# Optimization experiments

Measured on AMD Instinct MI355X. Metric: run time of the kernel, lower is better.

## Reference

```python
"""Hybrid bidirectional encoder trunk: 4 interleaved layers (HGRN2 -> 2-D neighbourhood attention -> MLA -> HGRN2).

Each layer: x += 0.5*SwiGLU(RMSNorm(x)); x += Mixer_(i mod 3)(RMSNorm(x)); x += 0.5*SwiGLU(RMSNorm(x)).
Input x: (BATCH, SEQ, D_MODEL) float32. Output: (BATCH, SEQ, D_MODEL).
"""
import jax, jax.numpy as jnp
from jax import lax
import numpy as np

D_MODEL = 1024
BATCH = 8
SEQ = 4096
DEPTH = 4

N_MIXERS = 3
GRID_W = 64
D_FF = 2816
NORM_EPS = 1e-6
HG_HEADS = 8
HG_DK = D_MODEL // HG_HEADS
HG_DV = D_MODEL // HG_HEADS
HG_CHUNK = 16
NA_HEADS = 16
NA_HEAD_DIM = D_MODEL // NA_HEADS
NA_WIN_R = 8
NA_WIN_C = 16
MLA_HEADS = 16
MLA_Q_LORA = 768
MLA_KV_LORA = 256
MLA_NOPE = 64
MLA_ROPE = 32
MLA_V = 64
ROPE_THETA = 10000.0
Q_BLOCK = 128
N_A = (DEPTH + 2) // 3
N_B = (DEPTH + 1) // 3
N_C = DEPTH // 3
NEG_INF = -1e30


def _rms_norm(x, g):
    xf = x.astype(jnp.float32)
    y = xf * lax.rsqrt(jnp.mean(xf * xf, axis=-1, keepdims=True) + NORM_EPS)
    return (y * g.astype(jnp.float32)).astype(x.dtype)


def _swiglu(x, w_gu, w_down):
    g, u = jnp.split(x @ w_gu, 2, axis=-1)
    return (jax.nn.silu(g) * u) @ w_down


def _rope(x, pos):
    half = x.shape[-1] // 2
    inv_freq = ROPE_THETA ** (-jnp.arange(half, dtype=jnp.float32) / half)
    ang = pos.astype(jnp.float32)[:, None] * inv_freq[None, :]
    cos = jnp.cos(ang)[:, None, :]
    sin = jnp.sin(ang)[:, None, :]
    xf = x.astype(jnp.float32)
    x1, x2 = xf[..., :half], xf[..., half:]
    return jnp.concatenate([x1 * cos - x2 * sin, x2 * cos + x1 * sin], axis=-1).astype(x.dtype)


def _gla_chunk_scan(q, k, v, logf):
    H, T, dk = q.shape
    dv = v.shape[-1]
    n = T // HG_CHUNK
    q = q.reshape(H, n, HG_CHUNK, dk)
    k = k.reshape(H, n, HG_CHUNK, dk)
    v = v.reshape(H, n, HG_CHUNK, dv)
    b = jnp.cumsum(logf.reshape(H, n, HG_CHUNK, dk), axis=2)
    tri = np.tril(np.ones((HG_CHUNK, HG_CHUNK), dtype=bool))[:, :, None]
    diff = b[:, :, :, None, :] - b[:, :, None, :, :]
    decay = jnp.where(tri, jnp.exp(jnp.where(tri, diff, 0.0)), 0.0)
    attn = jnp.einsum('hntd,hntsd,hnsd->hnts', q, decay, k)
    o_intra = jnp.einsum('hnts,hnsv->hntv', attn, v)
    b_last = b[:, :, -1, :]
    q_inter = q * jnp.exp(b)
    k_inter = k * jnp.exp(b_last[:, :, None, :] - b)
    chunk_kv = jnp.einsum('hncd,hncv->hndv', k_inter, v)

    def step(state, inp):
        q_c, dl, kv_c = inp
        o_c = jnp.einsum('hcd,hdv->hcv', q_c, state)
        state = jnp.exp(dl)[..., None] * state + kv_c
        return state, o_c

    s0 = jnp.zeros((H, dk, dv), q.dtype)
    _, o_inter = lax.scan(step, s0, (q_inter.transpose(1, 0, 2, 3), b_last.transpose(1, 0, 2), chunk_kv.transpose(1, 0, 2, 3)))
    o = o_intra + o_inter.transpose(1, 0, 2, 3)
    return o.reshape(H, T, dv)


def _hgrn2_mixer(h, w_in, g_norm, w_out, lb):
    B, T, _ = h.shape
    q, zf, zb, i, g = jnp.split(h @ w_in, 5, axis=-1)

    def to_heads(t, d):
        return t.reshape(B, T, HG_HEADS, d).transpose(0, 2, 1, 3).astype(jnp.float32)

    lbh = lb.astype(jnp.float32).reshape(HG_HEADS, 1, HG_DK)
    log_lb = jnp.log(lbh)
    log_1m_lb = jnp.log1p(-lbh)

    def forget(z):
        logf = jnp.logaddexp(log_lb, log_1m_lb + jax.nn.log_sigmoid(to_heads(z, HG_DK)))
        return 1.0 - jnp.exp(logf), logf

    k_f, logf_f = forget(zf)
    k_b, logf_b = forget(zb)
    qh = to_heads(q, HG_DK) * (HG_DK ** -0.5)
    vh = to_heads(i, HG_DV)

    def per_seq(a):
        q_s, kf_s, lf_s, kb_s, lbw_s, v_s = a
        fwd = _gla_chunk_scan(q_s, kf_s, v_s, lf_s)
        bwd = _gla_chunk_scan(q_s[:, ::-1], kb_s[:, ::-1], v_s[:, ::-1], lbw_s[:, ::-1])[:, ::-1]
        return fwd + bwd

    o = lax.map(per_seq, (qh, k_f, logf_f, k_b, logf_b, vh))
    o = o.transpose(0, 2, 1, 3)
    gh = g.reshape(B, T, HG_HEADS, HG_DV).astype(jnp.float32)
    o = _rms_norm(o, g_norm) * jax.nn.silu(gh)
    return o.reshape(B, T, D_MODEL).astype(h.dtype) @ w_out


def _na_mixer(h, w_in, q_norm, k_norm, rpb, w_out):
    B, T, _ = h.shape
    rows = T // GRID_W
    win_r = min(NA_WIN_R, rows)
    q, k, v = jnp.split(h @ w_in, 3, axis=-1)
    shp = (B, rows, GRID_W, NA_HEADS, NA_HEAD_DIM)
    q = _rms_norm(q.reshape(shp), q_norm)
    k = _rms_norm(k.reshape(shp), k_norm)
    v = v.reshape(shp)
    cols = np.arange(GRID_W)
    col_start = np.clip(cols - NA_WIN_C // 2, 0, GRID_W - NA_WIN_C)
    col_mask = (cols[None, :] >= col_start[:, None]) & (cols[None, :] < col_start[:, None] + NA_WIN_C)
    col_off = np.clip(cols[None, :] - cols[:, None] + NA_WIN_C - 1, 0, 2 * NA_WIN_C - 2)
    rpb_cols = rpb.astype(jnp.float32)[:, :, col_off]
    scale = NA_HEAD_DIM ** -0.5

    def attend_row(r):
        r0 = jnp.clip(r - win_r // 2, 0, rows - win_r)
        q_r = lax.dynamic_index_in_dim(q, r, axis=1, keepdims=False)
        k_blk = lax.dynamic_slice_in_dim(k, r0, win_r, axis=1)
        v_blk = lax.dynamic_slice_in_dim(v, r0, win_r, axis=1)
        s = jnp.einsum('bqhd,brkhd->bhqrk', q_r, k_blk).astype(jnp.float32) * scale
        row_off = r0 + jnp.arange(win_r) - r + NA_WIN_R - 1
        bias = jnp.take(rpb_cols, row_off, axis=1).transpose(0, 2, 1, 3)
        s = jnp.where(col_mask[:, None, :], s + bias, NEG_INF)
        p = jax.nn.softmax(s.reshape(B, NA_HEADS, GRID_W, win_r * GRID_W), axis=-1)
        p = p.reshape(B, NA_HEADS, GRID_W, win_r, GRID_W).astype(v.dtype)
        return jnp.einsum('bhqrk,brkhd->bqhd', p, v_blk)

    o = lax.map(attend_row, jnp.arange(rows))
    o = o.transpose(1, 0, 2, 3, 4).reshape(B, T, D_MODEL)
    return o @ w_out


def _dense_attention_blocks(q, k, v):
    B, T, H, dqk = q.shape
    n_blk = T // Q_BLOCK
    scale = dqk ** -0.5
    q_blocks = q.reshape(B, n_blk, Q_BLOCK, H, dqk).transpose(1, 0, 2, 3, 4)

    def attend(q_b):
        s = jnp.einsum('bqhd,bkhd->bhqk', q_b, k).astype(jnp.float32) * scale
        p = jax.nn.softmax(s, axis=-1).astype(v.dtype)
        return jnp.einsum('bhqk,bkhd->bqhd', p, v)

    o = lax.map(attend, q_blocks)
    return o.transpose(1, 0, 2, 3, 4).reshape(B, T, H * v.shape[-1])


def _mla_mixer(h, w_in, q_a_norm, w_uq, kv_a_norm, w_ukv, q_norm, k_norm, w_out):
    B, T, _ = h.shape
    c = h @ w_in
    c_q = c[..., :MLA_Q_LORA]
    c_kv = c[..., MLA_Q_LORA:MLA_Q_LORA + MLA_KV_LORA]
    k_rope = c[..., MLA_Q_LORA + MLA_KV_LORA:]
    q = (_rms_norm(c_q, q_a_norm) @ w_uq).reshape(B, T, MLA_HEADS, MLA_NOPE + MLA_ROPE)
    kv = (_rms_norm(c_kv, kv_a_norm) @ w_ukv).reshape(B, T, MLA_HEADS, MLA_NOPE + MLA_V)
    k_rope = jnp.broadcast_to(k_rope[:, :, None, :], (B, T, MLA_HEADS, MLA_ROPE))
    k = jnp.concatenate([kv[..., :MLA_NOPE], k_rope], axis=-1)
    v = kv[..., MLA_NOPE:]
    q = _rms_norm(q, q_norm)
    k = _rms_norm(k, k_norm)
    pos = jnp.arange(T)
    q = jnp.concatenate([q[..., :MLA_NOPE], _rope(q[..., MLA_NOPE:], pos)], axis=-1)
    k = jnp.concatenate([k[..., :MLA_NOPE], _rope(k[..., MLA_NOPE:], pos)], axis=-1)
    return _dense_attention_blocks(q, k, v) @ w_out


def setup_inputs(seed: int = 0) -> dict:
    key = jax.random.key(seed)
    ks = iter(jax.random.split(key, 32))

    def nrm(shape, scale):
        return jax.random.normal(next(ks), shape, jnp.float32) * scale

    def gain(shape):
        return 1.0 + nrm(shape, 0.02)

    D = D_MODEL
    qk_dim = MLA_NOPE + MLA_ROPE
    return {
        'x': nrm((BATCH, SEQ, D), 1.0),
        'ffn1_norm': gain((DEPTH, D)),
        'ffn1_w_gu': nrm((DEPTH, D, 2 * D_FF), D ** -0.5),
        'ffn1_w_down': nrm((DEPTH, D_FF, D), D_FF ** -0.5),
        'mix_norm': gain((DEPTH, D)),
        'ffn2_norm': gain((DEPTH, D)),
        'ffn2_w_gu': nrm((DEPTH, D, 2 * D_FF), D ** -0.5),
        'ffn2_w_down': nrm((DEPTH, D_FF, D), D_FF ** -0.5),
        'hg_lb_logits': nrm((DEPTH, HG_HEADS * HG_DK), 0.5),
        'hg_w_in': nrm((N_A, D, 5 * D), D ** -0.5),
        'hg_g_norm': gain((N_A, HG_DV)),
        'hg_w_out': nrm((N_A, D, D), D ** -0.5),
        'na_w_in': nrm((N_B, D, 3 * D), D ** -0.5),
        'na_q_norm': gain((N_B, NA_HEAD_DIM)),
        'na_k_norm': gain((N_B, NA_HEAD_DIM)),
        'na_rpb': nrm((N_B, NA_HEADS, 2 * NA_WIN_R - 1, 2 * NA_WIN_C - 1), 0.2),
        'na_w_out': nrm((N_B, D, D), D ** -0.5),
        'mla_w_in': nrm((N_C, D, MLA_Q_LORA + MLA_KV_LORA + MLA_ROPE), D ** -0.5),
        'mla_q_a_norm': gain((N_C, MLA_Q_LORA)),
        'mla_w_uq': nrm((N_C, MLA_Q_LORA, MLA_HEADS * qk_dim), MLA_Q_LORA ** -0.5),
        'mla_kv_a_norm': gain((N_C, MLA_KV_LORA)),
        'mla_w_ukv': nrm((N_C, MLA_KV_LORA, MLA_HEADS * (MLA_NOPE + MLA_V)), MLA_KV_LORA ** -0.5),
        'mla_q_norm': gain((N_C, qk_dim)),
        'mla_k_norm': gain((N_C, qk_dim)),
        'mla_w_out': nrm((N_C, MLA_HEADS * MLA_V, D), (MLA_HEADS * MLA_V) ** -0.5),
    }


def reference(x, ffn1_norm, ffn1_w_gu, ffn1_w_down, mix_norm, ffn2_norm, ffn2_w_gu, ffn2_w_down,
              hg_lb_logits, hg_w_in, hg_g_norm, hg_w_out,
              na_w_in, na_q_norm, na_k_norm, na_rpb, na_w_out,
              mla_w_in, mla_q_a_norm, mla_w_uq, mla_kv_a_norm, mla_w_ukv, mla_q_norm, mla_k_norm, mla_w_out):
    gam = jnp.cumsum(jax.nn.softmax(hg_lb_logits.astype(jnp.float32), axis=0), axis=0)
    lb_all = gam - gam[0:1]
    ia = ib = ic = 0
    for layer in range(DEPTH):
        x = x + 0.5 * _swiglu(_rms_norm(x, ffn1_norm[layer]), ffn1_w_gu[layer], ffn1_w_down[layer])
        h = _rms_norm(x, mix_norm[layer])
        kind = layer % N_MIXERS
        if kind == 0:
            y = _hgrn2_mixer(h, hg_w_in[ia], hg_g_norm[ia], hg_w_out[ia], lb_all[layer])
            ia += 1
        elif kind == 1:
            y = _na_mixer(h, na_w_in[ib], na_q_norm[ib], na_k_norm[ib], na_rpb[ib], na_w_out[ib])
            ib += 1
        else:
            y = _mla_mixer(h, mla_w_in[ic], mla_q_a_norm[ic], mla_w_uq[ic], mla_kv_a_norm[ic], mla_w_ukv[ic],
                           mla_q_norm[ic], mla_k_norm[ic], mla_w_out[ic])
            ic += 1
        x = x + y
        x = x + 0.5 * _swiglu(_rms_norm(x, ffn2_norm[layer]), ffn2_w_gu[layer], ffn2_w_down[layer])
    return x
```

## Files before the change

### kernel.hip

```cpp
#include <hip/hip_runtime.h>
#include <hip/hip_cooperative_groups.h>
#include <cstdio>
#include <cstdint>
namespace cg = cooperative_groups;

#ifndef MULTI_LAUNCH
#define MULTI_LAUNCH 0
#endif

typedef unsigned short u16;
typedef unsigned int u32;
using bf16x8 = __attribute__((ext_vector_type(8))) short;
using bf16x4 = __attribute__((ext_vector_type(4))) short;
using f32x4 = __attribute__((ext_vector_type(4))) float;
using u32x2 = __attribute__((ext_vector_type(2))) unsigned int;
using u32x4 = __attribute__((ext_vector_type(4))) unsigned int;

#define DI __device__ __forceinline__
#define MFMA32(a, b, c) __builtin_amdgcn_mfma_f32_16x16x32_bf16((a), (b), (c), 0, 0, 0)

constexpr int MTOK = 32768;
constexpr float EPS = 1e-6f;
constexpr float LOG2E = 1.4426950408889634f;

// ... 79 lines not shown
        int kl = kq + 4 * i;
        tile[kl * 65 + nl] = ok ? src[(size_t)(k0 + kl) * N + col] : 0.f;
      }
    }
    __syncthreads();
    {
      const int kp = (tid & 31) * 2, nq = tid >> 5;
#pragma unroll
      for (int i = 0; i < 8; ++i) {
        int n = nq + 8 * i;
        *(u32*)(dst + (size_t)(n0 + n) * K + k0 + kp) = pack2(tile[kp * 65 + n], tile[(kp + 1) * 65 + n]);
      }
    }
    __syncthreads();
  }
}

DI void cvt_layer(const Params& p, int layer, char* smem) {
  const int kind = layer % 3, mi = layer / 3;
  char* ws = p.ws;
  for (int task = 0; task < 8; ++task) {
    const float* src = nullptr; size_t off = 0; int K = 0, N = 0, Nd = 0, mode = 0;
    if (task == 0) { src = p.ffn1_w_gu + (size_t)layer * 1024 * 5632; off = OFF_WGU1; K = 1024; N = 5632; Nd = 5632; mode = 1; }
    else if (task == 1) { src = p.ffn1_w_down + (size_t)layer * 2816 * 1024; off = OFF_WDN1; K = 2816; N = 1024; Nd = 1024; }
    else if (task == 2) { src = p.ffn2_w_gu + (size_t)layer * 1024 * 5632; off = OFF_WGU2; K = 1024; N = 5632; Nd = 5632; mode = 1; }
    else if (task == 3) { src = p.ffn2_w_down + (size_t)layer * 2816 * 1024; off = OFF_WDN2; K = 2816; N = 1024; Nd = 1024; }
    else if (kind == 0) {
      if (task == 4) { src = p.hg_w_in + (size_t)mi * 1024 * 5120; off = OFF_WMIX; K = 1024; N = 5120; Nd = 5120; }
      else if (task == 5) { src = p.hg_w_out + (size_t)mi * 1024 * 1024; off = OFF_WMIX + 10485760; K = 1024; N = 1024; Nd = 1024; }
    } else if (kind == 1) {
      if (task == 4) { src = p.na_w_in + (size_t)mi * 1024 * 3072; off = OFF_WMIX; K = 1024; N = 3072; Nd = 3072; }
      else if (task == 5) { src = p.na_w_out + (size_t)mi * 1024 * 1024; off = OFF_WMIX + 6291456; K = 1024; N = 1024; Nd = 1024; }
    } else {
      if (task == 4) { src = p.mla_w_in + (size_t)mi * 1024 * 1056; off = OFF_WMIX; K = 1024; N = 1056; Nd = 1152; }
      else if (task == 5) { src = p.mla_w_uq + (size_t)mi * 768 * 1536; off = OFF_WMIX + 2359296; K = 768; N = 1536; Nd = 1536; }
      else if (task == 6) { src = p.mla_w_ukv + (size_t)mi * 256 * 2048; off = OFF_WMIX + 4718592; K = 256; N = 2048; Nd = 2048; }
      else if (task == 7) { src = p.mla_w_out + (size_t)mi * 1024 * 1024; off = OFF_WMIX + 5767168; K = 1024; N = 1024; Nd = 1024; }
    }
    if (src) cvt_tiles(src, (u16*)(ws + off), K, N, Nd, mode, smem);
  }
}

DI void norm_phase(const float* __restrict__ src, const float* __restrict__ gain, u16* __restrict__ dst, float* copy_dst, int rows) {
  const int lane = otid() & 63, wid = otid() >> 6;
  f32x4 g[4];
#pragma unroll
  for (int i = 0; i < 4; ++i) g[i] = *(const f32x4*)(gain + i * 256 + lane * 4);
  const int stride = gridDim.x * 4;
  for (int row = blockIdx.x * 4 + wid; row < rows; row += stride * 4) {
    f32x4 v[4][4];
#pragma unroll
    for (int j = 0; j < 4; ++j) {
      const int rj = row + j * stride;
      if (rj < rows) {
#pragma unroll
        for (int i = 0; i < 4; ++i) v[j][i] = *(const f32x4*)(src + (size_t)rj * 1024 + i * 256 + lane * 4);
      }
    }
#pragma unroll
    for (int j = 0; j < 4; ++j) {
      const int rj = row + j * stride;
      if (rj < rows) {
        float ss = 0.f;
#pragma unroll
        for (int i = 0; i < 4; ++i) ss += v[j][i][0] * v[j][i][0] + v[j][i][1] * v[j][i][1] + v[j][i][2] * v[j][i][2] + v[j][i][3] * v[j][i][3];
        ss = wave_sum(ss);
        const float rstd = rsqrtf(ss * (1.f / 1024.f) + EPS);
#pragma unroll
        for (int i = 0; i < 4; ++i) {
          f32x4 y = v[j][i] * rstd * g[i];
          *(u32x2*)(dst + (size_t)rj * 1024 + i * 256 + lane * 4) = pack4(y);
          if (copy_dst) *(f32x4*)(copy_dst + (size_t)rj * 1024 + i * 256 + lane * 4) = v[j][i];
        }
      }
    }
  }
}

#define GLDS16(gp, lp) __builtin_amdgcn_global_load_lds((const unsigned*)(gp), (unsigned*)(lp), 16, 0, 0)

constexpr int G_STAGE = 24576, G_WOFF = 16384, G_NS = 3, G_MT = 8;

template <class Epi>
DI void gemm_tile(const u16* __restrict__ A, int lda, const u16* __restrict__ W, int K, int m0, int n0, const Epi& epi, char* smem) {
  const int tid = otid(), lane = tid & 63, wid = tid >> 6;
  const int wm = wid >> 1, wn = wid & 1, fr = lane & 15, fq = lane >> 4;
  f32x4 acc[4][G_MT];
#pragma unroll
  for (int i = 0; i < 4; ++i)
#pragma unroll
    for (int j = 0; j < G_MT; ++j) acc[i][j] = zero4();
  const int lrow = tid >> 2, lc = (tid & 3) ^ ((tid >> 4) & 3);
  const u16* ga = A + (size_t)lrow * lda + lc * 8;
  const u16* gw = W + (size_t)lrow * K + lc * 8;
  char* sdst = smem + tid * 16;
  const int ro = (fq ^ (fr >> 2)) * 16;
  const char* sa_rd = smem + (wm * 128 + fr) * 64 + ro;
  const char* sw_rd = smem + G_WOFF + (wn * 64 + fr) * 64 + ro;
  const int nk = K >> 5;
  __builtin_amdgcn_s_barrier();
  asm volatile("" ::: "memory");
#pragma unroll
  for (int s = 0; s < 2; ++s) {
#pragma unroll
    for (int i = 0; i < 4; ++i) GLDS16(ga + (size_t)(64 * i) * lda + s * 32, sdst + s * G_STAGE + i * 4096);
#pragma unroll
    for (int i = 0; i < 2; ++i) GLDS16(gw + (size_t)(64 * i) * K + s * 32, sdst + s * G_STAGE + G_WOFF + i * 4096);
  }
  int slot = 0;
  for (int t = 0; t < nk; ++t) {
    if (t + 1 < nk) asm volatile("s_waitcnt vmcnt(6)" ::: "memory");
    else asm volatile("s_waitcnt vmcnt(0)" ::: "memory");
    __builtin_amdgcn_s_barrier();
    asm volatile("" ::: "memory");
    if (t + 2 < nk) {
      int is = slot + 2; if (is >= G_NS) is -= G_NS;
      const int k0 = (t + 2) << 5;
#pragma unroll
      for (int i = 0; i < 4; ++i) GLDS16(ga + (size_t)(64 * i) * lda + k0, sdst + is * G_STAGE + i * 4096);
#pragma unroll
      for (int i = 0; i < 2; ++i) GLDS16(gw + (size_t)(64 * i) * K + k0, sdst + is * G_STAGE + G_WOFF + i * 4096);
    }
    const int cur = slot * G_STAGE;
    bf16x8 af[G_MT], wf[4];
#pragma unroll
    for (int i = 0; i < 4; ++i) wf[i] = *(const bf16x8*)(sw_rd + cur + i * 1024);
#pragma unroll
    for (int i = 0; i < 4; ++i) af[i] = *(const bf16x8*)(sa_rd + cur + i * 1024);
    __builtin_amdgcn_sched_barrier(0);
    acc[0][0] = MFMA32(wf[0], af[0], acc[0][0]);
    __builtin_amdgcn_sched_barrier(0);
#pragma unroll
    for (int i = 4; i < G_MT; ++i) af[i] = *(const bf16x8*)(sa_rd + cur + i * 1024);
    __builtin_amdgcn_sched_barrier(0);
#pragma unroll
    for (int mt = 0; mt < 4; ++mt)
#pragma unroll
      for (int nt = 0; nt < 4; ++nt) if (mt + nt > 0) acc[nt][mt] = MFMA32(wf[nt], af[mt], acc[nt][mt]);
    __builtin_amdgcn_sched_barrier(0);
#pragma unroll
    for (int mt = 4; mt < G_MT; ++mt)
#pragma unroll
      for (int nt = 0; nt < 4; ++nt) acc[nt][mt] = MFMA32(wf[nt], af[mt], acc[nt][mt]);
    if (++slot == G_NS) slot = 0;
  }
  epi(acc, m0 + wm * 128, n0 + wn * 64, fr, fq);
}

template <class Epi>
DI void gemm_phase(const u16* A, int lda, const u16* W, int K, int Mrows, int Ncols, const Epi& epi, char* smem) {
  const int mtn = Mrows >> 8, ntn = Ncols >> 7;
  const int ntiles = mtn * ntn;
  constexpr int GM = 16;
  for (int tile = blockIdx.x; tile < ntiles; tile += gridDim.x) {
    const int group = tile / (GM * ntn), rem = tile % (GM * ntn);
    const int mt = group * GM + (rem % GM), nt = rem / GM;
    gemm_tile(A + (size_t)mt * 256 * lda, lda, W + (size_t)nt * 128 * K, K, mt * 256, nt * 128, epi, smem);
  }
  __syncthreads();
}

struct EpiSwiglu {
  u16* act;
  DI void operator()(f32x4 (&acc)[4][G_MT], int mb, int nb, int fr, int fq) const {
#pragma unroll
    for (int mt = 0; mt < G_MT; ++mt) {
      const int m = mb + mt * 16 + fr;
#pragma unroll
      for (int np = 0; np < 2; ++np) {
        const f32x4 g = acc[2 * np][mt], u = acc[2 * np + 1][mt];
        f32x4 r;
#pragma unroll
        for (int j = 0; j < 4; ++j) r[j] = siluf_(g[j]) * u[j];
        const int jc = (nb >> 1) + np * 16 + fq * 4;
        *(u32x2*)(act + (size_t)m * 2816 + jc) = pack4(r);
      }
    }
  }
};

struct EpiResid {
  float* X; float scale;
  DI void operator()(f32x4 (&acc)[4][G_MT], int mb, int nb, int fr, int fq) const {
#pragma unroll
    for (int mt = 0; mt < G_MT; ++mt) {
      const int m = mb + mt * 16 + fr;
#pragma unroll
      for (int nt = 0; nt < 4; ++nt) {
        f32x4* ptr = (f32x4*)(X + (size_t)m * 1024 + nb + nt * 16 + fq * 4);
        f32x4 v = *ptr;
        v += acc[nt][mt] * scale;
        *ptr = v;
      }
    }
  }
};

struct EpiStore {
  u16* out; int ldo; int nmax;
  DI void operator()(f32x4 (&acc)[4][G_MT], int mb, int nb, int fr, int fq) const {
#pragma unroll
    for (int mt = 0; mt < G_MT; ++mt) {
      const int m = mb + mt * 16 + fr;
#pragma unroll
      for (int nt = 0; nt < 4; ++nt) {
        const int n = nb + nt * 16 + fq * 4;
        if (n < nmax) *(u32x2*)(out + (size_t)m * ldo + n) = pack4(acc[nt][mt]);
      }
    }
  }
};

struct EpiHgIn {
  u16 *Q, *LFf, *LFb, *V, *G; const float* lb;
  DI void operator()(f32x4 (&acc)[4][G_MT], int mb, int nb, int fr, int fq) const {
    const int seg = nb >> 10, c0 = nb & 1023;
    u16* dst = seg == 0 ? Q : seg == 1 ? LFf : seg == 2 ? LFb : seg == 3 ? V : G;
#pragma unroll
    for (int mt = 0; mt < G_MT; ++mt) {
      const int m = mb + mt * 16 + fr;
#pragma unroll
      for (int nt = 0; nt < 4; ++nt) {
        const int c = c0 + nt * 16 + fq * 4;
        f32x4 a = acc[nt][mt], r;
        if (seg == 0) r = a * 0.08838834764831845f;
        else if (seg == 3) r = a;
        else if (seg == 4) {
#pragma unroll
          for (int j = 0; j < 4; ++j) r[j] = siluf_(a[j]);
        } else {
          const f32x4 l4 = *(const f32x4*)(lb + c);
#pragma unroll
          for (int j = 0; j < 4; ++j) {
            float z = fminf(fmaxf(a[j], -30.f), 30.f);
            float f = l4[j] + (1.f - l4[j]) * sigmoidf_(z);
            r[j] = __logf(f);
          }
        }
        *(u32x2*)(dst + (size_t)m * 1024 + c) = pack4(r);
      }
// ... 415 lines not shown
  const int lane = otid() & 63, wid = otid() >> 6;
  const int h = lane >> 2, sub = lane & 3;
  const float QS = 0.10206207261596577f * LOG2E;
  for (int m = blockIdx.x * 4 + wid; m < MTOK; m += gridDim.x * 4) {
    const int t = m & 4095;
    const f32x4 cs = *(const f32x4*)(RC + t * 16 + sub * 4), sn = *(const f32x4*)(RS + t * 16 + sub * 4);
#pragma unroll
    for (int which = 0; which < 2; ++which) {
      float nope[16]; f32x4 ra, rb;
      u16* dstp = (which == 0 ? Q : Kout) + (size_t)m * 1536 + h * 96;
      const float* gn = which == 0 ? gq : gk;
      if (which == 0) {
        const u32x4 w0 = *(const u32x4*)(dstp + sub * 16), w1 = *(const u32x4*)(dstp + sub * 16 + 8);
#pragma unroll
        for (int e = 0; e < 8; ++e) { nope[e] = bfget(w0, e); nope[8 + e] = bfget(w1, e); }
        const u32x2 a2 = *(const u32x2*)(dstp + 64 + sub * 4), b2 = *(const u32x2*)(dstp + 80 + sub * 4);
        ra[0] = bflo(a2[0]); ra[1] = bfhi(a2[0]); ra[2] = bflo(a2[1]); ra[3] = bfhi(a2[1]);
        rb[0] = bflo(b2[0]); rb[1] = bfhi(b2[0]); rb[2] = bflo(b2[1]); rb[3] = bfhi(b2[1]);
      } else {
        const u16* kp = KVRAW + (size_t)m * 2048 + h * 128 + sub * 16;
        const u32x4 w0 = *(const u32x4*)kp, w1 = *(const u32x4*)(kp + 8);
#pragma unroll
        for (int e = 0; e < 8; ++e) { nope[e] = bfget(w0, e); nope[8 + e] = bfget(w1, e); }
        ra = *(const f32x4*)(KROPE + (size_t)m * 32 + sub * 4);
        rb = *(const f32x4*)(KROPE + (size_t)m * 32 + 16 + sub * 4);
      }
      float ss = 0.f;
#pragma unroll
      for (int e = 0; e < 16; ++e) ss += nope[e] * nope[e];
#pragma unroll
      for (int e = 0; e < 4; ++e) ss += ra[e] * ra[e] + rb[e] * rb[e];
      ss += __shfl_xor(ss, 1); ss += __shfl_xor(ss, 2);
      const float rstd = rsqrtf(ss * (1.f / 96.f) + EPS) * (which == 0 ? QS : 1.f);
      u32x4 o0, o1;
#pragma unroll
      for (int e2 = 0; e2 < 4; ++e2) {
        o0[e2] = pack2(nope[2 * e2] * rstd * gn[sub * 16 + 2 * e2], nope[2 * e2 + 1] * rstd * gn[sub * 16 + 2 * e2 + 1]);
        o1[e2] = pack2(nope[8 + 2 * e2] * rstd * gn[sub * 16 + 8 + 2 * e2], nope[9 + 2 * e2] * rstd * gn[sub * 16 + 9 + 2 * e2]);
      }
      f32x4 oa, ob;
#pragma unroll
      for (int e = 0; e < 4; ++e) {
        const float a = ra[e] * rstd * gn[64 + sub * 4 + e], bq = rb[e] * rstd * gn[80 + sub * 4 + e];
        oa[e] = a * cs[e] - bq * sn[e];
        ob[e] = bq * cs[e] + a * sn[e];
      }
      *(u32x4*)(dstp + sub * 16) = o0; *(u32x4*)(dstp + sub * 16 + 8) = o1;
      *(u32x2*)(dstp + 64 + sub * 4) = pack4(oa); *(u32x2*)(dstp + 80 + sub * 4) = pack4(ob);
    }
  }
}

DI void mla_vt_phase(const u16* __restrict__ KVRAW, u16* __restrict__ VT, char* smem) {
  u16* tile = (u16*)smem;
  const int tid = otid();
  for (int item = blockIdx.x; item < 8192; item += gridDim.x) {
    const int tt = item & 63, bh = item >> 6, b = bh >> 4, h = bh & 15;
    {
      const int row = tid >> 2, part = tid & 3;
      const u16* src = KVRAW + ((size_t)b * 4096 + tt * 64 + row) * 2048 + h * 128 + 64 + part * 16;
      const u32x4 w0 = *(const u32x4*)src, w1 = *(const u32x4*)(src + 8);
      u32* d32 = (u32*)(tile + row * 66 + part * 16);
#pragma unroll
      for (int e = 0; e < 4; ++e) { d32[e] = w0[e]; d32[4 + e] = w1[e]; }
    }
    __syncthreads();
    {
      const int d = tid >> 2, tp = (tid & 3) * 16;
      u32x4 o0, o1;
#pragma unroll
      for (int e2 = 0; e2 < 4; ++e2) {
        o0[e2] = (u32)tile[(tp + 2 * e2) * 66 + d] | ((u32)tile[(tp + 2 * e2 + 1) * 66 + d] << 16);
        o1[e2] = (u32)tile[(tp + 8 + 2 * e2) * 66 + d] | ((u32)tile[(tp + 9 + 2 * e2) * 66 + d] << 16);
      }
      u16* dst = VT + ((size_t)(bh * 64 + d)) * 4096 + tt * 64 + tp;
      *(u32x4*)dst = o0; *(u32x4*)(dst + 8) = o1;
    }
    __syncthreads();
  }
}

constexpr int FA_KROW = 208, FA_VROW = 144, FA_KT = 64 * FA_KROW, FA_BUF = FA_KT + 64 * FA_VROW;
DI void mla_attn_item(const u16* __restrict__ Q, const u16* __restrict__ Kb, const u16* __restrict__ VT, u16* __restrict__ O, int item, char* smem) {
  const int qb = item & 31, bh = item >> 5, b = bh >> 4, h = bh & 15;
  const int tid = otid(), lane = tid & 63, wid = tid >> 6, fr = lane & 15, fq = lane >> 4;
  bf16x8 qf[2][3];
#pragma unroll
  for (int qt = 0; qt < 2; ++qt) {
    const size_t tq = (size_t)b * 4096 + qb * 128 + wid * 32 + qt * 16 + fr;
#pragma unroll
    for (int ks = 0; ks < 3; ++ks) qf[qt][ks] = *(const bf16x8*)(Q + tq * 1536 + h * 96 + ks * 32 + fq * 8);
  }
  f32x4 o[4][2];
#pragma unroll
  for (int i = 0; i < 4; ++i) { o[i][0] = zero4(); o[i][1] = zero4(); }
  float mrun[2] = {-1e30f, -1e30f}, lrun[2] = {0.f, 0.f};
  const u16* kg[3]; int ks_off[3];
#pragma unroll
  for (int i = 0; i < 3; ++i) {
    const int c = tid + 256 * i, row = c / 12, kc = c % 12;
    kg[i] = Kb + ((size_t)b * 4096 + row) * 1536 + h * 96 + kc * 8;
    ks_off[i] = row * FA_KROW + kc * 16;
  }
  const u16* vg[2]; int vs_off[2];
#pragma unroll
  for (int i = 0; i < 2; ++i) {
    const int c = tid + 256 * i, d = c >> 3, kc = c & 7;
    vg[i] = VT + ((size_t)(bh * 64 + d)) * 4096 + kc * 8;
    vs_off[i] = FA_KT + d * FA_VROW + kc * 16;
  }
  u32x4 rk[3], rv[2];
#pragma unroll
  for (int i = 0; i < 3; ++i) rk[i] = *(const u32x4*)(kg[i]);
#pragma unroll
  for (int i = 0; i < 2; ++i) rv[i] = *(const u32x4*)(vg[i]);
#pragma unroll
  for (int i = 0; i < 3; ++i) *(u32x4*)(smem + ks_off[i]) = rk[i];
#pragma unroll
  for (int i = 0; i < 2; ++i) *(u32x4*)(smem + vs_off[i]) = rv[i];
  __syncthreads();
  for (int kt = 0; kt < 64; ++kt) {
    const int cur = (kt & 1) * FA_BUF, nxt = FA_BUF - cur;
    if (kt + 1 < 64) {
      const size_t key0 = (size_t)(kt + 1) * 64;
#pragma unroll
      for (int i = 0; i < 3; ++i) rk[i] = *(const u32x4*)(kg[i] + key0 * 1536);
#pragma unroll
      for (int i = 0; i < 2; ++i) rv[i] = *(const u32x4*)(vg[i] + key0);
    }
    f32x4 s[4][2];
#pragma unroll
    for (int k4 = 0; k4 < 4; ++k4) {
      s[k4][0] = zero4(); s[k4][1] = zero4();
#pragma unroll
      for (int ks = 0; ks < 3; ++ks) {
        const bf16x8 kf = *(const bf16x8*)(smem + cur + (k4 * 16 + fr) * FA_KROW + ks * 64 + fq * 16);
        s[k4][0] = MFMA32(kf, qf[0][ks], s[k4][0]);
        s[k4][1] = MFMA32(kf, qf[1][ks], s[k4][1]);
      }
    }
    bf16x8 pp[2][2];
    {
      float lm[2];
#pragma unroll
      for (int qt = 0; qt < 2; ++qt) {
        float mx = fmaxf(fmaxf(s[0][qt][0], s[0][qt][1]), fmaxf(s[0][qt][2], s[0][qt][3]));
#pragma unroll
        for (int k4 = 1; k4 < 4; ++k4) mx = fmaxf(mx, fmaxf(fmaxf(s[k4][qt][0], s[k4][qt][1]), fmaxf(s[k4][qt][2], s[k4][qt][3])));
        lm[qt] = mx;
      }
      if (__any((lm[0] > mrun[0] + 8.f) || (lm[1] > mrun[1] + 8.f))) {
#pragma unroll
        for (int qt = 0; qt < 2; ++qt) {
          float mx = lm[qt];
          mx = fmaxf(mx, __shfl_xor(mx, 16)); mx = fmaxf(mx, __shfl_xor(mx, 32));
          const float mnew = fmaxf(mrun[qt], mx);
          const float alpha = __builtin_amdgcn_exp2f(mrun[qt] - mnew);
          mrun[qt] = mnew;
          lrun[qt] *= alpha;
#pragma unroll
          for (int dt = 0; dt < 4; ++dt) o[dt][qt] = o[dt][qt] * alpha;
        }
      }
#pragma unroll
      for (int qt = 0; qt < 2; ++qt) {
        const float mr = mrun[qt];
        float ps = 0.f;
#pragma unroll
        for (int k4 = 0; k4 < 4; ++k4)
#pragma unroll
          for (int j = 0; j < 4; ++j) { const float pv = __builtin_amdgcn_exp2f(s[k4][qt][j] - mr); s[k4][qt][j] = pv; ps += pv; }
        lrun[qt] += ps;
        pp[qt][0] = pack8(s[0][qt], s[1][qt]);
        pp[qt][1] = pack8(s[2][qt], s[3][qt]);
      }
    }
#pragma unroll
    for (int dt = 0; dt < 4; ++dt)
#pragma unroll
      for (int a = 0; a < 2; ++a) {
        const char* vp = smem + cur + FA_KT + (dt * 16 + fr) * FA_VROW + (a * 32 + fq * 4) * 2;
        const bf16x8 vf = cat4(*(const bf16x4*)vp, *(const bf16x4*)(vp + 32));
        o[dt][0] = MFMA32(vf, pp[0][a], o[dt][0]);
        o[dt][1] = MFMA32(vf, pp[1][a], o[dt][1]);
      }
    if (kt + 1 < 64) {
#pragma unroll
      for (int i = 0; i < 3; ++i) *(u32x4*)(smem + nxt + ks_off[i]) = rk[i];
#pragma unroll
      for (int i = 0; i < 2; ++i) *(u32x4*)(smem + nxt + vs_off[i]) = rv[i];
    }
    __syncthreads();
  }
#pragma unroll
  for (int qt = 0; qt < 2; ++qt) {
    float l = lrun[qt];
    l += __shfl_xor(l, 16); l += __shfl_xor(l, 32);
    const float inv = 1.f / l;
    const size_t tq = (size_t)b * 4096 + qb * 128 + wid * 32 + qt * 16 + fr;
#pragma unroll
    for (int dt = 0; dt < 4; ++dt) *(u32x2*)(O + tq * 1024 + h * 64 + dt * 16 + fq * 4) = pack4(o[dt][qt] * inv);
  }
}

#define XB_TMO      128
#define XB_XCNT(j)  (256  + 64 * (j))
#define XB_XSUB(j)  (1280 + 64 * (j))
#define XB_XGEN(j)  (2304 + 64 * (j))
#define XB_TOP      3328
#define XB_TOPGEN   3392
#define XCD_BAR_WORDS 3456
#define XB_SPIN_CAP (1u << 22)
DI unsigned xb_ld(unsigned* p) { return __hip_atomic_load(p, __ATOMIC_RELAXED, __HIP_MEMORY_SCOPE_AGENT); }
DI unsigned xb_add(unsigned* p, unsigned v) { return __hip_atomic_fetch_add(p, v, __ATOMIC_RELAXED, __HIP_MEMORY_SCOPE_AGENT); }
DI unsigned xb_xcc_id() { return (unsigned)__builtin_amdgcn_s_getreg((3 << 11) | 20) & 0xFu; }
#define XB_SPIN(cond, bar) do { unsigned _sp = 0; while (cond) { __builtin_amdgcn_s_sleep(1); \
    if ((++_sp & 255u) == 0u) { if (xb_ld(&(bar)[XB_TMO])) break; if (_sp > XB_SPIN_CAP) { atomicAdd(&(bar)[XB_TMO], 1u); break; } } } } while (0)

DI void xcd_barrier_complete(unsigned* bar, unsigned x, unsigned& nloc, unsigned& nx) {
  const unsigned G = gridDim.x;
  unsigned sum, cnt, mine, sp = 0u;
  for (;;) {
    sum = 0u; cnt = 0u; mine = 0u;
#pragma unroll
    for (unsigned j = 0; j < 16; ++j) { const unsigned c = xb_ld(&bar[XB_XCNT(j)]); sum += c; cnt += (c > 0u) ? 1u : 0u; mine = (j == x) ? c : mine; }
    if (sum == G) break;
    __builtin_amdgcn_s_sleep(1);
    if ((++sp & 255u) == 0u) { if (xb_ld(&bar[XB_TMO])) break; if (sp > XB_SPIN_CAP) { atomicAdd(&bar[XB_TMO], 1u); break; } }
  }
  nloc = mine > 0u ? mine : 1u; nx = cnt > 0u ? cnt : 1u;
}

DI void xcd_barrier(unsigned* bar, volatile unsigned* st) {
  asm volatile("s_waitcnt vmcnt(0)" ::: "memory");
  __syncthreads();
  if (threadIdx.x == 0) {
    __builtin_amdgcn_s_waitcnt(0);
    const unsigned x = xb_xcc_id();
    unsigned nloc = st[0], nx = st[1];
    if (nloc == 0u) { xcd_barrier_complete(bar, x, nloc, nx); st[0] = nloc; st[1] = nx; }
    const unsigned old = xb_add(&bar[XB_XSUB(x)], 1u);
    const unsigned gen = old / nloc;
    if (old + 1u == (gen + 1u) * nloc) {
      __builtin_amdgcn_fence(__ATOMIC_RELEASE, "agent");
      asm volatile("s_waitcnt vmcnt(0)" ::: "memory");
      const unsigned og = xb_add(&bar[XB_TOP], 1u);
      const unsigned tg = og / nx;
      if (og + 1u == (tg + 1u) * nx) xb_add(&bar[XB_TOPGEN], 1u);
      else XB_SPIN(xb_ld(&bar[XB_TOPGEN]) == tg, bar);
      __builtin_amdgcn_fence(__ATOMIC_ACQUIRE, "agent");
      xb_add(&bar[XB_XGEN(x)], 1u);
      asm volatile("s_waitcnt vmcnt(0)" ::: "memory");
    } else {
      XB_SPIN(xb_ld(&bar[XB_XGEN(x)]) == gen, bar);
      __builtin_amdgcn_fence(__ATOMIC_ACQUIRE, "agent");
      asm volatile("s_waitcnt vmcnt(0)" ::: "memory");
    }
  }
  __syncthreads();
}

#ifndef ENMASK
#define ENMASK 0xffffffffu
#endif
#define EN(i) ((ENMASK >> (i)) & 1u)
#ifndef DUPMASK
#define DUPMASK 0u
#endif
#define DUP(i) ((DUPMASK >> (i)) & 1u)
#ifndef BAR2
#define BAR2 0
#endif
#define PHASE_BEGIN(i) if (EN(i) && pc >= p.lo && pc < p.hi) for (int rep_ = 0; rep_ < 1 + (int)DUP(i); ++rep_) {
#define PHASE_END } { if (pc >= p.lo && pc + 1 < p.hi) { if (pc == p.lo) grid.sync(); else { xcd_barrier(bar, st); if (BAR2) xcd_barrier(bar, st); } } ++pc; }

__global__ void __launch_bounds__(256, 2) mega(Params p) {
  __shared__ __attribute__((aligned(16))) char smem[73728 + 16];
  cg::grid_group grid = cg::this_grid();
  int pc = 0;
  char* ws = p.ws;
  unsigned* bar = (unsigned*)(ws + OFF_BAR);
  volatile unsigned* st = (volatile unsigned*)(smem + 73728);
// ... 8 lines not shown
    for (int stage = 0; stage < 3; ++stage) {
      if (stage != 1) {
        const float* ng = (stage == 0 ? p.ffn1_norm : p.ffn2_norm) + layer * 1024;
        const u16* wgu = (const u16*)(ws + (stage == 0 ? OFF_WGU1 : OFF_WGU2));
        const u16* wdn = (const u16*)(ws + (stage == 0 ? OFF_WDN1 : OFF_WDN2));
        u16* ACT = (u16*)R;
        PHASE_BEGIN(0)
          const bool first = (layer == 0 && stage == 0);
          if (stage == 0) { if (layer == 0) init_tables(p); cvt_layer(p, layer, smem); }
          norm_phase(first ? p.x : p.X, ng, H, first ? p.X : nullptr, MTOK);
        PHASE_END
        PHASE_BEGIN(1)
          gemm_phase(H, 1024, wgu, 1024, MTOK, 5632, EpiSwiglu{ACT}, smem);
        PHASE_END
        PHASE_BEGIN(2)
          gemm_phase(ACT, 2816, wdn, 2816, MTOK, 1024, EpiResid{p.X, 0.5f}, smem);
        PHASE_END
      } else {
        PHASE_BEGIN(3)
          norm_phase(p.X, p.mix_norm + layer * 1024, H, nullptr, MTOK);
        PHASE_END
        if (kind == 0) {
          constexpr size_t SZ = 32 * MiB;
          HgBufs hb;
          hb.Q = (u16*)(R + 0 * SZ); hb.LFf = (u16*)(R + 1 * SZ); hb.LFb = (u16*)(R + 2 * SZ); hb.V = (u16*)(R + 3 * SZ); hb.G = (u16*)(R + 4 * SZ);
          hb.QIf = (u16*)(R + 5 * SZ); hb.QIb = (u16*)(R + 6 * SZ); hb.KITf = (u16*)(R + 7 * SZ); hb.KITb = (u16*)(R + 8 * SZ);
          hb.VTc = (u16*)(R + 9 * SZ); hb.OI = (u16*)(R + 10 * SZ); hb.OF = hb.Q; hb.OB = hb.LFf; hb.Y = hb.LFb;
          hb.DECf = (float*)(R + 11 * SZ); hb.DECb = (float*)(R + 11 * SZ + 4 * MiB);
          const u16* w_in = (const u16*)(ws + OFF_WMIX); const u16* w_out = (const u16*)(ws + OFF_WMIX + 10485760);
          for (int half = 0; half < 2; ++half) {
            PHASE_BEGIN(4)
              gemm_phase(H + (size_t)half * 16384 * 1024, 1024, w_in, 1024, 16384, 5120, EpiHgIn{hb.Q, hb.LFf, hb.LFb, hb.V, hb.G, LB + layer * 1024}, smem);
            PHASE_END
            PHASE_BEGIN(5)
              hg_prep_phase(hb, smem);
            PHASE_END
            PHASE_BEGIN(6)
              hg_scan_phase(hb, smem);
            PHASE_END
            PHASE_BEGIN(7)
              hg_combine_phase(hb, p.hg_g_norm + mi * 128, 16384);
            PHASE_END
            PHASE_BEGIN(8)
              gemm_phase(hb.Y, 1024, w_out, 1024, 16384, 1024, EpiResid{p.X + (size_t)half * 16384 * 1024, 1.0f}, smem);
            PHASE_END
          }
        } else if (kind == 1) {
          u16* Qn = (u16*)R; u16* Kn = (u16*)(R + 64 * MiB); u16* VT = (u16*)(R + 128 * MiB); u16* On = (u16*)(R + 192 * MiB);
          const u16* w_in = (const u16*)(ws + OFF_WMIX); const u16* w_out = (const u16*)(ws + OFF_WMIX + 6291456);
          PHASE_BEGIN(9)
            gemm_phase(H, 1024, w_in, 1024, MTOK, 3072, EpiNaIn{Qn, Kn, VT, p.na_q_norm + mi * 64, p.na_k_norm + mi * 64}, smem);
          PHASE_END
          PHASE_BEGIN(10)
            const int tid_ = otid(), lane = tid_ & 63, wid = tid_ >> 6, fr = lane & 15, fq = lane >> 4;
            for (int item = blockIdx.x * 4 + wid; item < 32768; item += gridDim.x * 4)
              na_attn_item(Qn, Kn, VT, p.na_rpb + (size_t)mi * 16 * 15 * 31, On, item, fr, fq);
          PHASE_END
          PHASE_BEGIN(11)
            gemm_phase(On, 1024, w_out, 1024, MTOK, 1024, EpiResid{p.X, 1.0f}, smem);
          PHASE_END
        } else {
          u16* VT = H;
          u16* CRAW = (u16*)R; u16* On = (u16*)R;
          u16* CQN = (u16*)(R + 66 * MiB); u16* CKVN = (u16*)(R + 114 * MiB); u16* Kk = (u16*)(R + 66 * MiB);
          float* KROPE = (float*)(R + 162 * MiB);
          u16* Qq = (u16*)(R + 166 * MiB); u16* KVRAW = (u16*)(R + 262 * MiB);
          const u16* w_in = (const u16*)(ws + OFF_WMIX); const u16* w_uq = (const u16*)(ws + OFF_WMIX + 2359296);
          const u16* w_ukv = (const u16*)(ws + OFF_WMIX + 4718592); const u16* w_out = (const u16*)(ws + OFF_WMIX + 5767168);
          PHASE_BEGIN(12)
            gemm_phase(H, 1024, w_in, 1024, MTOK, 1152, EpiStore{CRAW, 1056, 1056}, smem);
          PHASE_END
          PHASE_BEGIN(13)
            mla_norm_phase(CRAW, p.mla_q_a_norm + mi * 768, p.mla_kv_a_norm + mi * 256, CQN, CKVN, KROPE);
          PHASE_END
          PHASE_BEGIN(14)
            gemm_phase(CQN, 768, w_uq, 768, MTOK, 1536, EpiStore{Qq, 1536, 1536}, smem);
            gemm_phase(CKVN, 256, w_ukv, 256, MTOK, 2048, EpiStore{KVRAW, 2048, 2048}, smem);
          PHASE_END
          PHASE_BEGIN(15)
            mla_prep_phase(Qq, KVRAW, KROPE, Kk, p.mla_q_norm + mi * 96, p.mla_k_norm + mi * 96, RC, RS);
            mla_vt_phase(KVRAW, VT, smem);
          PHASE_END
          PHASE_BEGIN(16)
            for (int item = blockIdx.x; item < 4096; item += gridDim.x) mla_attn_item(Qq, Kk, VT, On, item, smem);
          PHASE_END
          PHASE_BEGIN(17)
            gemm_phase(On, 1024, w_out, 1024, MTOK, 1024, EpiResid{p.X, 1.0f}, smem);
          PHASE_END
        }
      }
    }
  }
}

static int count_phases() {
  int n = 0;
  for (int layer = 0; layer < 4; ++layer) {
    int kind = layer % 3;
    n += 3 + 3 + 1;
    n += kind == 0 ? 10 : kind == 1 ? 3 : 6;
  }
  return n;
}

extern "C" void kernel_launch(void* const* d_in, const int* in_sizes, int n_in, void* d_out, int out_size, void* d_ws, size_t ws_size, hipStream_t stream) {
  if (ws_size < WS_NEED) { fprintf(stderr, "workspace too small: %zu < %zu\n", ws_size, WS_NEED); return; }
  static int grid_blocks = 0;
  if (!grid_blocks) {
    int dev = 0, cus = 0, per_cu = 0;
    hipGetDevice(&dev);
    hipDeviceGetAttribute(&cus, hipDeviceAttributeMultiprocessorCount, dev);
    hipOccupancyMaxActiveBlocksPerMultiprocessor(&per_cu, mega, 256, 0);
    if (per_cu > 2) per_cu = 2;
    grid_blocks = cus * per_cu;
  }
  Params p{};
  const float** pf = (const float**)&p;
  for (int i = 0; i < 25; ++i) pf[i] = (const float*)d_in[i];
  p.X = (float*)d_out; p.ws = (char*)d_ws;
  const int total = count_phases();
#if MULTI_LAUNCH
  for (int ph = 0; ph < total; ++ph) {
    p.lo = ph; p.hi = ph + 1;
    hipLaunchKernelGGL(mega, dim3(grid_blocks), dim3(256), 0, stream, p);
  }
#else
  hipMemsetAsync((char*)d_ws + OFF_BAR, 0, 16384, stream);
  p.lo = 0; p.hi = total;
  void* args[] = {&p};
  hipError_t e = hipLaunchCooperativeKernel((void*)mega, dim3(grid_blocks), dim3(256), args, 0, stream);
  if (e != hipSuccess) fprintf(stderr, "cooperative launch failed: %s (grid %d)\n", hipGetErrorString(e), grid_blocks);
#endif
}
```

Before: 11.84 ms.

## Pipeline GEMM loads across tiles and double MLA attention query block

The persistent GEMM loop is flattened into a single stream of k-steps across all of a block's tiles. Prefetch for the next tile is therefore issued during the tail of the current one, removing the pipeline drain and refill at each tile boundary. Separately, the MLA flash-attention item now covers 256 queries instead of 128, halving the number of items. This halves how often the K/V tiles are reloaded from global memory and LDS, at the cost of more accumulator registers and possibly lower occupancy or worse load balance.

```diff
diff --git a/kernel.hip b/kernel.hip
--- a/kernel.hip
+++ b/kernel.hip
@@ -185,80 +185,89 @@
 constexpr int G_STAGE = 24576, G_WOFF = 16384, G_NS = 3, G_MT = 8;
 
 template <class Epi>
-DI void gemm_tile(const u16* __restrict__ A, int lda, const u16* __restrict__ W, int K, int m0, int n0, const Epi& epi, char* smem) {
-  const int tid = otid(), lane = tid & 63, wid = tid >> 6;
-  const int wm = wid >> 1, wn = wid & 1, fr = lane & 15, fq = lane >> 4;
-  f32x4 acc[4][G_MT];
-#pragma unroll
-  for (int i = 0; i < 4; ++i)
-#pragma unroll
-    for (int j = 0; j < G_MT; ++j) acc[i][j] = zero4();
-  const int lrow = tid >> 2, lc = (tid & 3) ^ ((tid >> 4) & 3);
-  const u16* ga = A + (size_t)lrow * lda + lc * 8;
-  const u16* gw = W + (size_t)lrow * K + lc * 8;
-  char* sdst = smem + tid * 16;
-  const int ro = (fq ^ (fr >> 2)) * 16;
-  const char* sa_rd = smem + (wm * 128 + fr) * 64 + ro;
-  const char* sw_rd = smem + G_WOFF + (wn * 64 + fr) * 64 + ro;
-  const int nk = K >> 5;
-  __builtin_amdgcn_s_barrier();
-  asm volatile("" ::: "memory");
-#pragma unroll
-  for (int s = 0; s < 2; ++s) {
-#pragma unroll
-    for (int i = 0; i < 4; ++i) GLDS16(ga + (size_t)(64 * i) * lda + s * 32, sdst + s * G_STAGE + i * 4096);
-#pragma unroll
-    for (int i = 0; i < 2; ++i) GLDS16(gw + (size_t)(64 * i) * K + s * 32, sdst + s * G_STAGE + G_WOFF + i * 4096);
-  }
-  int slot = 0;
-  for (int t = 0; t < nk; ++t) {
-    if (t + 1 < nk) asm volatile("s_waitcnt vmcnt(6)" ::: "memory");
-    else asm volatile("s_waitcnt vmcnt(0)" ::: "memory");
+DI void gemm_phase(const u16* __restrict__ A, int lda, const u16* __restrict__ W, int K, int Mrows, int Ncols, const Epi& epi, char* smem) {
+  const int mtn = Mrows >> 8, ntn = Ncols >> 7;
+  const int ntiles = mtn * ntn, nk = K >> 5;
+  constexpr int GM = 16;
+  const int bid = blockIdx.x, gsz = gridDim.x;
+  const int my_tiles = bid < ntiles ? (ntiles - bid + gsz - 1) / gsz : 0;
+  const int total = my_tiles * nk;
+  if (total > 0) {
+    const int tid = otid(), lane = tid & 63, wid = tid >> 6;
+    const int wm = wid >> 1, wn = wid & 1, fr = lane & 15, fq = lane >> 4;
+    f32x4 acc[4][G_MT];
+#pragma unroll
+    for (int i = 0; i < 4; ++i)
+#pragma unroll
+      for (int j = 0; j < G_MT; ++j) acc[i][j] = zero4();
+    const int lrow = tid >> 2, lc = (tid & 3) ^ ((tid >> 4) & 3);
+    char* sdst = smem + tid * 16;
+    const int ro = (fq ^ (fr >> 2)) * 16;
+    const char* sa_rd = smem + (wm * 128 + fr) * 64 + ro;
+    const char* sw_rd = smem + G_WOFF + (wn * 64 + fr) * 64 + ro;
+    int ij = 0, ik = 0;
+    const u16 *ga, *gw;
+    {
+      const int tile = bid, group = tile / (GM * ntn), rem = tile % (GM * ntn);
+      const int mt = group * GM + (rem % GM), nt = rem / GM;
+      ga = A + ((size_t)mt * 256 + lrow) * lda + lc * 8; gw = W + ((size_t)nt * 128 + lrow) * K + lc * 8;
+    }
     __builtin_amdgcn_s_barrier();
     asm volatile("" ::: "memory");
-    if (t + 2 < nk) {
-      int is = slot + 2; if (is >= G_NS) is -= G_NS;
-      const int k0 = (t + 2) << 5;
-#pragma unroll
-      for (int i = 0; i < 4; ++i) GLDS16(ga + (size_t)(64 * i) * lda + k0, sdst + is * G_STAGE + i * 4096);
-#pragma unroll
-      for (int i = 0; i < 2; ++i) GLDS16(gw + (size_t)(64 * i) * K + k0, sdst + is * G_STAGE + G_WOFF + i * 4096);
-    }
-    const int cur = slot * G_STAGE;
-    bf16x8 af[G_MT], wf[4];
-#pragma unroll
-    for (int i = 0; i < 4; ++i) wf[i] = *(const bf16x8*)(sw_rd + cur + i * 1024);
-#pragma unroll
-    for (int i = 0; i < 4; ++i) af[i] = *(const bf16x8*)(sa_rd + cur + i * 1024);
-    __builtin_amdgcn_sched_barrier(0);
-    acc[0][0] = MFMA32(wf[0], af[0], acc[0][0]);
-    __builtin_amdgcn_sched_barrier(0);
-#pragma unroll
-    for (int i = 4; i < G_MT; ++i) af[i] = *(const bf16x8*)(sa_rd + cur + i * 1024);
-    __builtin_amdgcn_sched_barrier(0);
-#pragma unroll
-    for (int mt = 0; mt < 4; ++mt)
-#pragma unroll
-      for (int nt = 0; nt < 4; ++nt) if (mt + nt > 0) acc[nt][mt] = MFMA32(wf[nt], af[mt], acc[nt][mt]);
-    __builtin_amdgcn_sched_barrier(0);
-#pragma unroll
-    for (int mt = 4; mt < G_MT; ++mt)
-#pragma unroll
-      for (int nt = 0; nt < 4; ++nt) acc[nt][mt] = MFMA32(wf[nt], af[mt], acc[nt][mt]);
-    if (++slot == G_NS) slot = 0;
-  }
-  epi(acc, m0 + wm * 128, n0 + wn * 64, fr, fq);
-}
-
-template <class Epi>
-DI void gemm_phase(const u16* A, int lda, const u16* W, int K, int Mrows, int Ncols, const Epi& epi, char* smem) {
-  const int mtn = Mrows >> 8, ntn = Ncols >> 7;
-  const int ntiles = mtn * ntn;
-  constexpr int GM = 16;
-  for (int tile = blockIdx.x; tile < ntiles; tile += gridDim.x) {
-    const int group = tile / (GM * ntn), rem = tile % (GM * ntn);
-    const int mt = group * GM + (rem % GM), nt = rem / GM;
-    gemm_tile(A + (size_t)mt * 256 * lda, lda, W + (size_t)nt * 128 * K, K, mt * 256, nt * 128, epi, smem);
+#define G_ISSUE(SLOT) do { \
+      const int k0_ = ik << 5; char* sd_ = sdst + (SLOT) * G_STAGE; \
+      _Pragma("unroll") for (int i = 0; i < 4; ++i) GLDS16(ga + (size_t)(64 * i) * lda + k0_, sd_ + i * 4096); \
+      _Pragma("unroll") for (int i = 0; i < 2; ++i) GLDS16(gw + (size_t)(64 * i) * K + k0_, sd_ + G_WOFF + i * 4096); \
+      if (++ik == nk) { ik = 0; ++ij; if (ij < my_tiles) { \
+        const int tile = bid + ij * gsz, group = tile / (GM * ntn), rem = tile % (GM * ntn); \
+        const int mt = group * GM + (rem % GM), nt = rem / GM; \
+        ga = A + ((size_t)mt * 256 + lrow) * lda + lc * 8; gw = W + ((size_t)nt * 128 + lrow) * K + lc * 8; } } } while (0)
+    G_ISSUE(0);
+    if (total > 1) G_ISSUE(1);
+    int slot = 0, ck = 0, cj = 0;
+    for (int step = 0; step < total; ++step) {
+      if (step + 1 < total) asm volatile("s_waitcnt vmcnt(6)" ::: "memory");
+      else asm volatile("s_waitcnt vmcnt(0)" ::: "memory");
+      __builtin_amdgcn_s_barrier();
+      asm volatile("" ::: "memory");
+      if (step + 2 < total) {
+        int is = slot + 2; if (is >= G_NS) is -= G_NS;
+        G_ISSUE(is);
+      }
+      const int cur = slot * G_STAGE;
+      bf16x8 af[G_MT], wf[4];
+#pragma unroll
+      for (int i = 0; i < 4; ++i) wf[i] = *(const bf16x8*)(sw_rd + cur + i * 1024);
+#pragma unroll
+      for (int i = 0; i < 4; ++i) af[i] = *(const bf16x8*)(sa_rd + cur + i * 1024);
+      __builtin_amdgcn_sched_barrier(0);
+      acc[0][0] = MFMA32(wf[0], af[0], acc[0][0]);
+      __builtin_amdgcn_sched_barrier(0);
+#pragma unroll
+      for (int i = 4; i < G_MT; ++i) af[i] = *(const bf16x8*)(sa_rd + cur + i * 1024);
+      __builtin_amdgcn_sched_barrier(0);
+#pragma unroll
+      for (int mt = 0; mt < 4; ++mt)
+#pragma unroll
+        for (int nt = 0; nt < 4; ++nt) if (mt + nt > 0) acc[nt][mt] = MFMA32(wf[nt], af[mt], acc[nt][mt]);
+      __builtin_amdgcn_sched_barrier(0);
+#pragma unroll
+      for (int mt = 4; mt < G_MT; ++mt)
+#pragma unroll
+        for (int nt = 0; nt < 4; ++nt) acc[nt][mt] = MFMA32(wf[nt], af[mt], acc[nt][mt]);
+      if (++slot == G_NS) slot = 0;
+      if (++ck == nk) {
+        const int tile = bid + cj * gsz, group = tile / (GM * ntn), rem = tile % (GM * ntn);
+        const int mt = group * GM + (rem % GM), nt = rem / GM;
+        epi(acc, mt * 256 + wm * 128, nt * 128 + wn * 64, fr, fq);
+#pragma unroll
+        for (int i = 0; i < 4; ++i)
+#pragma unroll
+          for (int j = 0; j < G_MT; ++j) acc[i][j] = zero4();
+        ck = 0; ++cj;
+      }
+    }
+#undef G_ISSUE
   }
   __syncthreads();
 }
@@ -840,19 +849,21 @@
 
 constexpr int FA_KROW = 208, FA_VROW = 144, FA_KT = 64 * FA_KROW, FA_BUF = FA_KT + 64 * FA_VROW;
 DI void mla_attn_item(const u16* __restrict__ Q, const u16* __restrict__ Kb, const u16* __restrict__ VT, u16* __restrict__ O, int item, char* smem) {
-  const int qb = item & 31, bh = item >> 5, b = bh >> 4, h = bh & 15;
+  const int qb = item & 15, bh = item >> 4, b = bh >> 4, h = bh & 15;
   const int tid = otid(), lane = tid & 63, wid = tid >> 6, fr = lane & 15, fq = lane >> 4;
-  bf16x8 qf[2][3];
-#pragma unroll
-  for (int qt = 0; qt < 2; ++qt) {
-    const size_t tq = (size_t)b * 4096 + qb * 128 + wid * 32 + qt * 16 + fr;
+  bf16x8 qf[4][3];
+#pragma unroll
+  for (int qt = 0; qt < 4; ++qt) {
+    const size_t tq = (size_t)b * 4096 + qb * 256 + wid * 64 + qt * 16 + fr;
 #pragma unroll
     for (int ks = 0; ks < 3; ++ks) qf[qt][ks] = *(const bf16x8*)(Q + tq * 1536 + h * 96 + ks * 32 + fq * 8);
   }
-  f32x4 o[4][2];
-#pragma unroll
-  for (int i = 0; i < 4; ++i) { o[i][0] = zero4(); o[i][1] = zero4(); }
-  float mrun[2] = {-1e30f, -1e30f}, lrun[2] = {0.f, 0.f};
+  f32x4 o[4][4];
+#pragma unroll
+  for (int i = 0; i < 4; ++i)
+#pragma unroll
+    for (int j = 0; j < 4; ++j) o[i][j] = zero4();
+  float mrun[4] = {-1e30f, -1e30f, -1e30f, -1e30f}, lrun[4] = {0.f, 0.f, 0.f, 0.f};
   const u16* kg[3]; int ks_off[3];
 #pragma unroll
   for (int i = 0; i < 3; ++i) {
@@ -886,62 +897,63 @@
 #pragma unroll
       for (int i = 0; i < 2; ++i) rv[i] = *(const u32x4*)(vg[i] + key0);
     }
-    f32x4 s[4][2];
-#pragma unroll
-    for (int k4 = 0; k4 < 4; ++k4) {
-      s[k4][0] = zero4(); s[k4][1] = zero4();
-#pragma unroll
-      for (int ks = 0; ks < 3; ++ks) {
-        const bf16x8 kf = *(const bf16x8*)(smem + cur + (k4 * 16 + fr) * FA_KROW + ks * 64 + fq * 16);
-        s[k4][0] = MFMA32(kf, qf[0][ks], s[k4][0]);
-        s[k4][1] = MFMA32(kf, qf[1][ks], s[k4][1]);
-      }
-    }
-    bf16x8 pp[2][2];
-    {
-      float lm[2];
-#pragma unroll
-      for (int qt = 0; qt < 2; ++qt) {
-        float mx = fmaxf(fmaxf(s[0][qt][0], s[0][qt][1]), fmaxf(s[0][qt][2], s[0][qt][3]));
-#pragma unroll
-        for (int k4 = 1; k4 < 4; ++k4) mx = fmaxf(mx, fmaxf(fmaxf(s[k4][qt][0], s[k4][qt][1]), fmaxf(s[k4][qt][2], s[k4][qt][3])));
-        lm[qt] = mx;
-      }
-      if (__any((lm[0] > mrun[0] + 8.f) || (lm[1] > mrun[1] + 8.f))) {
-#pragma unroll
-        for (int qt = 0; qt < 2; ++qt) {
-          float mx = lm[qt];
-          mx = fmaxf(mx, __shfl_xor(mx, 16)); mx = fmaxf(mx, __shfl_xor(mx, 32));
-          const float mnew = fmaxf(mrun[qt], mx);
-          const float alpha = __builtin_amdgcn_exp2f(mrun[qt] - mnew);
-          mrun[qt] = mnew;
-          lrun[qt] *= alpha;
-#pragma unroll
-          for (int dt = 0; dt < 4; ++dt) o[dt][qt] = o[dt][qt] * alpha;
+#pragma unroll
+    for (int kh = 0; kh < 2; ++kh) {
+      f32x4 s[2][4];
+#pragma unroll
+      for (int kl = 0; kl < 2; ++kl) {
+#pragma unroll
+        for (int qt = 0; qt < 4; ++qt) s[kl][qt] = zero4();
+#pragma unroll
+        for (int ks = 0; ks < 3; ++ks) {
+          const bf16x8 kf = *(const bf16x8*)(smem + cur + ((kh * 2 + kl) * 16 + fr) * FA_KROW + ks * 64 + fq * 16);
+#pragma unroll
+          for (int qt = 0; qt < 4; ++qt) s[kl][qt] = MFMA32(kf, qf[qt][ks], s[kl][qt]);
         }
       }
-#pragma unroll
-      for (int qt = 0; qt < 2; ++qt) {
-        const float mr = mrun[qt];
-        float ps = 0.f;
-#pragma unroll
-        for (int k4 = 0; k4 < 4; ++k4)
-#pragma unroll
-          for (int j = 0; j < 4; ++j) { const float pv = __builtin_amdgcn_exp2f(s[k4][qt][j] - mr); s[k4][qt][j] = pv; ps += pv; }
-        lrun[qt] += ps;
-        pp[qt][0] = pack8(s[0][qt], s[1][qt]);
-        pp[qt][1] = pack8(s[2][qt], s[3][qt]);
-      }
-    }
-#pragma unroll
-    for (int dt = 0; dt < 4; ++dt)
-#pragma unroll
-      for (int a = 0; a < 2; ++a) {
-        const char* vp = smem + cur + FA_KT + (dt * 16 + fr) * FA_VROW + (a * 32 + fq * 4) * 2;
+      bf16x8 pp[4];
+      {
+        float lm[4]; bool need = false;
+#pragma unroll
+        for (int qt = 0; qt < 4; ++qt) {
+          const float m0 = fmaxf(fmaxf(s[0][qt][0], s[0][qt][1]), fmaxf(s[0][qt][2], s[0][qt][3]));
+          const float m1 = fmaxf(fmaxf(s[1][qt][0], s[1][qt][1]), fmaxf(s[1][qt][2], s[1][qt][3]));
+          lm[qt] = fmaxf(m0, m1);
+          need = need || (lm[qt] > mrun[qt] + 8.f);
+        }
+        if (__any(need)) {
+#pragma unroll
+          for (int qt = 0; qt < 4; ++qt) {
+            float mx = lm[qt];
+            mx = fmaxf(mx, __shfl_xor(mx, 16)); mx = fmaxf(mx, __shfl_xor(mx, 32));
+            const float mnew = fmaxf(mrun[qt], mx);
+            const float alpha = __builtin_amdgcn_exp2f(mrun[qt] - mnew);
+            mrun[qt] = mnew;
+            lrun[qt] *= alpha;
+#pragma unroll
+            for (int dt = 0; dt < 4; ++dt) o[dt][qt] = o[dt][qt] * alpha;
+          }
+        }
+#pragma unroll
+        for (int qt = 0; qt < 4; ++qt) {
+          const float mr = mrun[qt];
+          float ps = 0.f;
+#pragma unroll
+          for (int kl = 0; kl < 2; ++kl)
+#pragma unroll
+            for (int j = 0; j < 4; ++j) { const float pv = __builtin_amdgcn_exp2f(s[kl][qt][j] - mr); s[kl][qt][j] = pv; ps += pv; }
+          lrun[qt] += ps;
+          pp[qt] = pack8(s[0][qt], s[1][qt]);
+        }
+      }
+#pragma unroll
+      for (int dt = 0; dt < 4; ++dt) {
+        const char* vp = smem + cur + FA_KT + (dt * 16 + fr) * FA_VROW + (kh * 32 + fq * 4) * 2;
         const bf16x8 vf = cat4(*(const bf16x4*)vp, *(const bf16x4*)(vp + 32));
-        o[dt][0] = MFMA32(vf, pp[0][a], o[dt][0]);
-        o[dt][1] = MFMA32(vf, pp[1][a], o[dt][1]);
-      }
+#pragma unroll
+        for (int qt = 0; qt < 4; ++qt) o[dt][qt] = MFMA32(vf, pp[qt], o[dt][qt]);
+      }
+    }
     if (kt + 1 < 64) {
 #pragma unroll
       for (int i = 0; i < 3; ++i) *(u32x4*)(smem + nxt + ks_off[i]) = rk[i];
@@ -951,11 +963,11 @@
     __syncthreads();
   }
 #pragma unroll
-  for (int qt = 0; qt < 2; ++qt) {
+  for (int qt = 0; qt < 4; ++qt) {
     float l = lrun[qt];
     l += __shfl_xor(l, 16); l += __shfl_xor(l, 32);
     const float inv = 1.f / l;
-    const size_t tq = (size_t)b * 4096 + qb * 128 + wid * 32 + qt * 16 + fr;
+    const size_t tq = (size_t)b * 4096 + qb * 256 + wid * 64 + qt * 16 + fr;
 #pragma unroll
     for (int dt = 0; dt < 4; ++dt) *(u32x2*)(O + tq * 1024 + h * 64 + dt * 16 + fq * 4) = pack4(o[dt][qt] * inv);
   }
@@ -1130,7 +1142,7 @@
             mla_vt_phase(KVRAW, VT, smem);
           PHASE_END
           PHASE_BEGIN(16)
-            for (int item = blockIdx.x; item < 4096; item += gridDim.x) mla_attn_item(Qq, Kk, VT, On, item, smem);
+            for (int item = blockIdx.x; item < 2048; item += gridDim.x) mla_attn_item(Qq, Kk, VT, On, item, smem);
           PHASE_END
           PHASE_BEGIN(17)
             gemm_phase(On, 1024, w_out, 1024, MTOK, 1024, EpiResid{p.X, 1.0f}, smem);
```

Measured after the change: 11.72 ms. No clear change (-1.0%).
